# Kernel tuning notes

Measured on AMD Instinct MI355X. Metric: run time of the kernel, lower is better.

The kernel has to match this reference:

```python
import jax, jax.numpy as jnp
from jax import lax

D_MODEL = 1024
BATCH = 8
SEQ = 4096
DEPTH = 2
DEC_BATCH = 32
DEC_SEQ = 32
PAST_LEN = 2048

CHUNK = 64
Q_BLOCK = 128
MIX_WIDTH = D_MODEL
FOX_HEADS = 8
FOX_HEAD_DIM = MIX_WIDTH // 2 // FOX_HEADS
FOX_WIDTH = FOX_HEADS * FOX_HEAD_DIM
MLA_HEADS = 4
MLA_NOPE_DIM = 128
MLA_ROPE_DIM = 64
MLA_V_DIM = MIX_WIDTH // 2 // MLA_HEADS
MLA_WIDTH = MLA_HEADS * MLA_V_DIM
MLA_Q_RANK = 256
MLA_KV_RANK = 128
ROPE_THETA = 10000.0
N_MEM = 256
X_HEADS = 4
X_HEAD_DIM = D_MODEL // X_HEADS
D_FF = 4 * D_MODEL
EPS = 1e-6
FORGET_BIAS = 2.0
IN_SPLITS = [FOX_WIDTH, 2 * FOX_WIDTH, 3 * FOX_WIDTH, 3 * FOX_WIDTH + FOX_HEADS,
             3 * FOX_WIDTH + FOX_HEADS + MLA_Q_RANK,
             3 * FOX_WIDTH + FOX_HEADS + MLA_Q_RANK + MLA_KV_RANK]
IN_COLS = 3 * FOX_WIDTH + FOX_HEADS + MLA_Q_RANK + MLA_KV_RANK + MLA_ROPE_DIM


def rmsnorm(x, g):
    xf = x.astype(jnp.float32)
    y = xf * lax.rsqrt(jnp.mean(jnp.square(xf), axis=-1, keepdims=True) + EPS)
    return (y * g.astype(jnp.float32)).astype(x.dtype)


def rope(x, pos):
    half = x.shape[-1] // 2
    inv = ROPE_THETA ** (-jnp.arange(half, dtype=jnp.float32) / half)
    ang = pos.astype(jnp.float32)[:, None] * inv[None, :]
    shape = (1, x.shape[1]) + (1,) * (x.ndim - 3) + (half,)
    cos = jnp.cos(ang).reshape(shape)
    sin = jnp.sin(ang).reshape(shape)
    xf = x.astype(jnp.float32)
    x1, x2 = xf[..., :half], xf[..., half:]
    return jnp.concatenate([x1 * cos - x2 * sin, x2 * cos + x1 * sin], axis=-1).astype(x.dtype)


def attend(q, k, v, q_pos, k_pos, mask_kind, f_q=None, f_k=None):
    scale = q.shape[-1] ** -0.5
    s = jnp.einsum("bqhd,bkhd->bhqk", q, k).astype(jnp.float32) * scale
    if f_q is not None:
        s = s + (jnp.swapaxes(f_q, 1, 2)[:, :, :, None] - jnp.swapaxes(f_k, 1, 2)[:, :, None, :])
    if mask_kind == "frame":
        allowed = k_pos[None, :] <= q_pos[:, None]
    else:
        allowed = (k_pos[None, :] // CHUNK) <= (q_pos[:, None] // CHUNK)
    s = jnp.where(allowed[None, None], s, -jnp.inf)
    p = jax.nn.softmax(s, axis=-1)
    return jnp.einsum("bhqk,bkhd->bqhd", p.astype(v.dtype), v)


def sweep_attention(q, k, v, q_pos, k_pos, mask_kind, f_q=None, f_k=None):
    b, sq, h, _ = q.shape
    if sq % Q_BLOCK != 0:
        return attend(q, k, v, q_pos, k_pos, mask_kind, f_q, f_k)
    nb = sq // Q_BLOCK

    def to_blocks(a):
        return jnp.moveaxis(a.reshape((b, nb, Q_BLOCK) + a.shape[2:]), 1, 0)

    qb = to_blocks(q)
    pb = q_pos.reshape(nb, Q_BLOCK)
    if f_q is None:
        out = lax.map(lambda a: attend(a[0], k, v, a[1], k_pos, mask_kind), (qb, pb))
    else:
        out = lax.map(lambda a: attend(a[0], k, v, a[1], k_pos, mask_kind, a[2], f_k),
                      (qb, pb, to_blocks(f_q)))
    return jnp.moveaxis(out, 0, 1).reshape(b, sq, h, v.shape[-1])


def memory_kv(mem, g, w_mk, w_mv):
    b, n, _ = mem.shape
    m = rmsnorm(mem, g)
    return ((m @ w_mk).reshape(b, n, X_HEADS, X_HEAD_DIM),
            (m @ w_mv).reshape(b, n, X_HEADS, X_HEAD_DIM))


def cross_attention(h, mk, mv, w_xq, w_xo):
    b, s, _ = h.shape
    q = (h @ w_xq).reshape(b, s, X_HEADS, X_HEAD_DIM)
    sc = jnp.einsum("bqhd,bkhd->bhqk", q, mk).astype(jnp.float32) * (X_HEAD_DIM ** -0.5)
    p = jax.nn.softmax(sc, axis=-1)
    o = jnp.einsum("bhqk,bkhd->bqhd", p.astype(mv.dtype), mv)
    return o.reshape(b, s, X_HEADS * X_HEAD_DIM) @ w_xo


def setup_inputs(seed: int = 0) -> dict:
    key = jax.random.key(seed)
    ks = jax.random.split(key, 28)
    f32 = jnp.float32

    def nrm(i, shape, scale=1.0):
        return jax.random.normal(ks[i], shape, f32) * scale

    def gain(i, shape):
        return 1.0 + 0.1 * nrm(i, shape)

    return {
        "x_prompt": nrm(0, (BATCH, SEQ, D_MODEL)),
        "x_sample": nrm(1, (DEC_BATCH, DEC_SEQ, D_MODEL)),
        "mem_prompt": nrm(2, (BATCH, N_MEM, D_MODEL)),
        "cache_fox_k": nrm(3, (DEPTH, DEC_BATCH, PAST_LEN, FOX_HEADS, FOX_HEAD_DIM)),
        "cache_fox_v": nrm(4, (DEPTH, DEC_BATCH, PAST_LEN, FOX_HEADS, FOX_HEAD_DIM)),
        "cache_fox_logf": jax.nn.log_sigmoid(FORGET_BIAS + nrm(5, (DEPTH, DEC_BATCH, PAST_LEN, FOX_HEADS))),
        "cache_mla_ckv": nrm(6, (DEPTH, DEC_BATCH, PAST_LEN, MLA_KV_RANK)),
        "cache_mla_krope": nrm(7, (DEPTH, DEC_BATCH, PAST_LEN, MLA_ROPE_DIM)),
        "cache_mem_k": nrm(8, (DEPTH, DEC_BATCH, N_MEM, X_HEADS, X_HEAD_DIM)),
        "cache_mem_v": nrm(9, (DEPTH, DEC_BATCH, N_MEM, X_HEADS, X_HEAD_DIM)),
        "norm_mix": gain(10, (DEPTH, D_MODEL)),
        "w_in": nrm(11, (DEPTH, D_MODEL, IN_COLS), D_MODEL ** -0.5),
        "b_forget": FORGET_BIAS + 0.1 * nrm(12, (DEPTH, FOX_HEADS)),
        "mla_q_norm": gain(13, (DEPTH, MLA_Q_RANK)),
        "w_uq": nrm(14, (DEPTH, MLA_Q_RANK, MLA_HEADS * (MLA_NOPE_DIM + MLA_ROPE_DIM)), MLA_Q_RANK ** -0.5),
        "mla_kv_norm": gain(15, (DEPTH, MLA_KV_RANK)),
        "w_ukv": nrm(16, (DEPTH, MLA_KV_RANK, MLA_HEADS * (MLA_NOPE_DIM + MLA_V_DIM)), MLA_KV_RANK ** -0.5),
        "w_out": nrm(17, (DEPTH, MIX_WIDTH, D_MODEL), MIX_WIDTH ** -0.5),
        "norm_cross": gain(18, (DEPTH, D_MODEL)),
        "norm_mem": gain(19, (DEPTH, D_MODEL)),
        "w_xq": nrm(20, (DEPTH, D_MODEL, X_HEADS * X_HEAD_DIM), D_MODEL ** -0.5),
        "w_mk": nrm(21, (DEPTH, D_MODEL, X_HEADS * X_HEAD_DIM), D_MODEL ** -0.5),
        "w_mv": nrm(22, (DEPTH, D_MODEL, X_HEADS * X_HEAD_DIM), D_MODEL ** -0.5),
        "w_xo": nrm(23, (DEPTH, X_HEADS * X_HEAD_DIM, D_MODEL), (X_HEADS * X_HEAD_DIM) ** -0.5),
        "norm_mlp": gain(24, (DEPTH, D_MODEL)),
        "w_up": nrm(25, (DEPTH, D_MODEL, D_FF), D_MODEL ** -0.5),
        "w_down": nrm(26, (DEPTH, D_FF, D_MODEL), D_FF ** -0.5),
        "norm_final": gain(27, (D_MODEL,)),
    }


def reference(x_prompt, x_sample, mem_prompt, cache_fox_k, cache_fox_v, cache_fox_logf,
              cache_mla_ckv, cache_mla_krope, cache_mem_k, cache_mem_v,
              norm_mix, w_in, b_forget, mla_q_norm, w_uq, mla_kv_norm, w_ukv, w_out,
              norm_cross, norm_mem, w_xq, w_mk, w_mv, w_xo, norm_mlp, w_up, w_down, norm_final):

    def mixers(h, pos, l, past):
        b, s, _ = h.shape
        z = h @ w_in[l]
        q_f, k_f, v_f, g_f, c_q, c_kv, k_r = jnp.split(z, IN_SPLITS, axis=-1)
        q_f = q_f.reshape(b, s, FOX_HEADS, FOX_HEAD_DIM)
        k_f = k_f.reshape(b, s, FOX_HEADS, FOX_HEAD_DIM)
        v_f = v_f.reshape(b, s, FOX_HEADS, FOX_HEAD_DIM)
        logf = jax.nn.log_sigmoid((g_f + b_forget[l]).astype(jnp.float32))
        c_kv = rmsnorm(c_kv, mla_kv_norm[l])
        k_r = rope(k_r, pos)
        rows = (k_f, v_f, logf, c_kv, k_r)
        if past is None:
            kf, vf, lf, ckv, kr, k_pos = k_f, v_f, logf, c_kv, k_r, pos
        else:
            pk, pv, plf, pckv, pkr = past
            kf = jnp.concatenate([pk, k_f], axis=1)
            vf = jnp.concatenate([pv, v_f], axis=1)
            lf = jnp.concatenate([plf.astype(jnp.float32), logf], axis=1)
            ckv = jnp.concatenate([pckv, c_kv], axis=1)
            kr = jnp.concatenate([pkr, k_r], axis=1)
            k_pos = jnp.arange(pk.shape[1] + s)
        cum = jnp.cumsum(lf, axis=1)
        fox = sweep_attention(q_f, kf, vf, pos, k_pos, "frame", cum[:, -s:], cum)
        sk = ckv.shape[1]
        q_m = (rmsnorm(c_q, mla_q_norm[l]) @ w_uq[l]).reshape(b, s, MLA_HEADS, MLA_NOPE_DIM + MLA_ROPE_DIM)
        q_m = jnp.concatenate([q_m[..., :MLA_NOPE_DIM], rope(q_m[..., MLA_NOPE_DIM:], pos)], axis=-1)
        kv = (ckv @ w_ukv[l]).reshape(b, sk, MLA_HEADS, MLA_NOPE_DIM + MLA_V_DIM)
        k_m = jnp.concatenate([kv[..., :MLA_NOPE_DIM],
                               jnp.broadcast_to(kr[:, :, None, :], (b, sk, MLA_HEADS, MLA_ROPE_DIM))], axis=-1)
        mla = sweep_attention(q_m, k_m, kv[..., MLA_NOPE_DIM:], pos, k_pos, "chunk")
        mixed = jnp.concatenate([fox.reshape(b, s, FOX_WIDTH), mla.reshape(b, s, MLA_WIDTH)], axis=-1)
        return mixed @ w_out[l], rows

    def layer(x, pos, l, past, mk, mv):
        mix, rows = mixers(rmsnorm(x, norm_mix[l]), pos, l, past)
        x = x + mix
        x = x + cross_attention(rmsnorm(x, norm_cross[l]), mk, mv, w_xq[l], w_xo[l])
        hm = rmsnorm(x, norm_mlp[l])
        x = x + jnp.square(jax.nn.relu(hm @ w_up[l])) @ w_down[l]
        return x, rows

    pos_p = jnp.arange(x_prompt.shape[1])
    pos_s = cache_fox_k.shape[2] + jnp.arange(x_sample.shape[1])
    xp, xs = x_prompt, x_sample
    rows_p, rows_s, mk_p, mv_p = [], [], [], []
    for l in range(DEPTH):
        mk, mv = memory_kv(mem_prompt, norm_mem[l], w_mk[l], w_mv[l])
        xp, rp = layer(xp, pos_p, l, None, mk, mv)
        past = (cache_fox_k[l], cache_fox_v[l], cache_fox_logf[l], cache_mla_ckv[l], cache_mla_krope[l])
        xs, rs = layer(xs, pos_s, l, past, cache_mem_k[l], cache_mem_v[l])
        rows_p.append(rp)
        rows_s.append(rs)
        mk_p.append(mk)
        mv_p.append(mv)

    def stack(rows, i):
        return jnp.stack([r[i] for r in rows])

    y_prompt = rmsnorm(xp, norm_final)
    y_sample = rmsnorm(xs, norm_final)
    return (y_prompt, y_sample,
            stack(rows_p, 0), stack(rows_p, 1), stack(rows_p, 2), stack(rows_p, 3), stack(rows_p, 4),
            jnp.stack(mk_p), jnp.stack(mv_p),
            stack(rows_s, 0), stack(rows_s, 1), stack(rows_s, 2), stack(rows_s, 3), stack(rows_s, 4))
```

## Files before the change

### kernel.hip

```cpp
#include <hip/hip_runtime.h>
#include <hip/hip_cooperative_groups.h>
#include <stdint.h>
#include <string.h>
#include <stdio.h>
namespace cg = cooperative_groups;

#ifndef COOP
#define COOP 1
#endif

#ifndef FOX_KT
#define FOX_KT 128
#endif
#ifndef FOX_PF
#define FOX_PF true
#endif
#ifndef MLA_PF
#define MLA_PF true
#endif
#ifndef LB_MIN
#define LB_MIN 2
#endif
#ifndef BM_BIG
#define BM_BIG 256
#endif
constexpr int NTHR = 512, NWV = 8;
#define DI __device__ __forceinline__
typedef unsigned short u16;
typedef short s16x8 __attribute__((ext_vector_type(8)));
typedef short s16x4 __attribute__((ext_vector_type(4)));
typedef __bf16 bfx8 __attribute__((ext_vector_type(8)));
typedef __bf16 bfx2 __attribute__((ext_vector_type(2)));
typedef float f32x16 __attribute__((ext_vector_type(16)));
typedef float f32x4 __attribute__((ext_vector_type(4)));
typedef float f32x2 __attribute__((ext_vector_type(2)));
typedef unsigned u32x4 __attribute__((ext_vector_type(4)));
typedef unsigned u32x2 __attribute__((ext_vector_type(2)));

constexpr int DM = 1024, NB = 8, SEQ = 4096, NL = 2, DB = 32, DS = 32, PAST = 2048;
constexpr int TP = NB * SEQ;
constexpr int TS = DB * DS;
constexpr int TT = TP + TS;
constexpr int SKS = PAST + DS;
constexpr int KROWS = TP + DB * SKS;
constexpr int INC = 1992, INP = 2048;
constexpr int NMEM = 256, MB = NB + DB;
constexpr int DFF = 4096;

constexpr size_t O_Y = 0;
constexpr size_t O_FKP = (size_t)TT * DM;
constexpr size_t O_FVP = O_FKP + (size_t)NL * TP * 512;
constexpr size_t O_FLP = O_FVP + (size_t)NL * TP * 512;
constexpr size_t O_CKP = O_FLP + (size_t)NL * TP * 8;
constexpr size_t O_KRP = O_CKP + (size_t)NL * TP * 128;
constexpr size_t O_MKP = O_KRP + (size_t)NL * TP * 64;
constexpr size_t O_MVP = O_MKP + (size_t)NL * NB * NMEM * 1024;
constexpr size_t O_FKS = O_MVP + (size_t)NL * NB * NMEM * 1024;
constexpr size_t O_FVS = O_FKS + (size_t)NL * TS * 512;
constexpr size_t O_FLS = O_FVS + (size_t)NL * TS * 512;
constexpr size_t O_CKS = O_FLS + (size_t)NL * TS * 8;
constexpr size_t O_KRS = O_CKS + (size_t)NL * TS * 128;
constexpr size_t O_END = O_KRS + (size_t)NL * TS * 64;

constexpr size_t al256(size_t x) { return (x + 255) / 256 * 256; }
constexpr size_t WE_IN = 0;
constexpr size_t WE_UQ = WE_IN + (size_t)INP * 1024;
constexpr size_t WE_UKV = WE_UQ + (size_t)768 * 256;
constexpr size_t WE_OUT = WE_UKV + (size_t)1024 * 128;
constexpr size_t WE_XQ = WE_OUT + (size_t)1024 * 1024;
constexpr size_t WE_MKV = WE_XQ + (size_t)1024 * 1024;
constexpr size_t WE_XO = WE_MKV + (size_t)2048 * 1024;
constexpr size_t WE_UP = WE_XO + (size_t)1024 * 1024;
constexpr size_t WE_DN = WE_UP + (size_t)4096 * 1024;
constexpr size_t WE_LAYER = WE_DN + (size_t)1024 * 4096;
constexpr size_t WS_WT = 0;
constexpr size_t WS_ROPE = al256(WS_WT + WE_LAYER * 2 * NL);
constexpr size_t WS_ACTA = al256(WS_ROPE + (size_t)4096 * 32 * 8);
constexpr size_t WS_QF = al256(WS_ACTA + (size_t)TT * 1024 * 2);
constexpr size_t WS_FOXK = al256(WS_QF + (size_t)TT * 512 * 2);
constexpr size_t WS_FOXV = al256(WS_FOXK + (size_t)KROWS * 512 * 2);
constexpr size_t WS_CUM = al256(WS_FOXV + (size_t)KROWS * 512 * 2);
constexpr size_t WS_ZC = al256(WS_CUM + (size_t)KROWS * 8 * 4);
constexpr size_t WS_CQN = al256(WS_ZC + (size_t)TT * 448 * 4);
constexpr size_t WS_CKV = al256(WS_CQN + (size_t)TT * 256 * 2);
constexpr size_t WS_KROPE = al256(WS_CKV + (size_t)KROWS * 128 * 2);
constexpr size_t WS_MEMK = al256(WS_KROPE + (size_t)KROWS * 64 * 2);
constexpr size_t WS_MEMV = al256(WS_MEMK + (size_t)NL * MB * NMEM * 1024 * 2);
constexpr size_t WS_HMEM = al256(WS_MEMV + (size_t)NL * MB * NMEM * 1024 * 2);
constexpr size_t WS_R1 = al256(WS_HMEM + (size_t)NL * NB * NMEM * 1024 * 2);
constexpr size_t R1_KV = 0;
constexpr size_t R1_QM = al256((size_t)KROWS * 1024 * 2);
constexpr size_t R1_U = 0;
constexpr size_t R1_XQ = 0;
constexpr size_t WS_BAR = al256(WS_R1 + (size_t)TT * 4096 * 2);
constexpr size_t WS_CTR = WS_BAR + 3456 * 4;
constexpr size_t WS_END = al256(WS_CTR + 4 * 256);
static_assert(R1_QM + (size_t)TT * 768 * 2 <= (size_t)TT * 4096 * 2, "R1 overflow");

constexpr int SMEM_BYTES = 131072;

struct Params {
  const float* in[28];
  float* out;
  char* ws;
  int wv;
  int pad;
};

DI int get_bid() { int t = blockIdx.x; asm volatile("" : "+s"(t)); return t; }
DI int get_nblk() { int t = gridDim.x; asm volatile("" : "+s"(t)); return t; }
DI int lane_id() { return (int)__builtin_amdgcn_mbcnt_hi(~0u, __builtin_amdgcn_mbcnt_lo(~0u, 0u)); }
DI int get_tid(int wv) { int t = (wv << 6) | lane_id(); asm volatile("" : "+v"(t)); return t; }
DI unsigned pk2(float a, float b) { f32x2 v = {a, b}; return __builtin_bit_cast(unsigned, __builtin_convertvector(v, bfx2)); }
DI u16 f2bf(float a) { return (u16)(pk2(a, 0.f) & 0xffffu); }
DI f32x16 mfma(s16x8 a, s16x8 b, f32x16 c) {
  return __builtin_amdgcn_mfma_f32_32x32x16_bf16(__builtin_bit_cast(bfx8, a), __builtin_bit_cast(bfx8, b), c, 0, 0, 0);
}
DI int crow(int i, int h) { return (i & 3) + 8 * (i >> 2) + 4 * h; }
DI float wave_sum(float v) {
#pragma unroll
  for (int m = 32; m >= 1; m >>= 1) v += __shfl_xor(v, m);
  return v;
}
DI float xhalf_max(float v) {
  auto rr = __builtin_amdgcn_permlane32_swap(__float_as_uint(v), __float_as_uint(v), false, false);
  return fmaxf(__uint_as_float(rr[0]), __uint_as_float(rr[1]));
}
DI float xhalf_sum(float v) {
  auto rr = __builtin_amdgcn_permlane32_swap(__float_as_uint(v), __float_as_uint(v), false, false);
  return __uint_as_float(rr[0]) + __uint_as_float(rr[1]);
}
DI int tok_krow(int tok) {
  if (tok < TP) return tok;
  const int s = tok - TP;
  return TP + (s >> 5) * SKS + PAST + (s & 31);
}
DI int tok_pos(int tok) { return tok < TP ? (tok & (SEQ - 1)) : PAST + ((tok - TP) & 31); }

enum { EPI_IN = 0, EPI_MEM, EPI_UQ, EPI_KV, EPI_RESID, EPI_XQ, EPI_UP, EPI_RESID0 };

template <int EPI, int MI>
DI void epilogue(const Params& P, int l, f32x16 (&acc)[MI][2], int mw, int nw, int r, int h) {
  float* out = P.out;
  char* ws = P.ws;
  if constexpr (EPI == EPI_IN) {
    u16* qf = (u16*)(ws + WS_QF);
    u16* fk = (u16*)(ws + WS_FOXK);
    u16* fv = (u16*)(ws + WS_FOXV);
    float* zc = (float*)(ws + WS_ZC);
    const float* bfg = P.in[12] + l * 8;
#pragma unroll
    for (int mi = 0; mi < MI; mi++) {
#pragma unroll
      for (int i = 0; i < 16; i++) {
        const int row = mw + mi * 32 + crow(i, h);
        const int kr = tok_krow(row);
        const bool isp = row < TP;
        const size_t orow = isp ? ((size_t)l * TP + row) : ((size_t)l * TS + (row - TP));
#pragma unroll
        for (int ni = 0; ni < 2; ni++) {
          const int col = nw + ni * 32 + r;
          const float v = acc[mi][ni][i];
          if (col < 512) {
            qf[(size_t)row * 512 + col] = f2bf(v);
          } else if (col < 1024) {
            const int c = col - 512;
            out[(isp ? O_FKP : O_FKS) + orow * 512 + c] = v;
            fk[(size_t)kr * 512 + c] = f2bf(v);
          } else if (col < 1536) {
            const int c = col - 1024;
            out[(isp ? O_FVP : O_FVS) + orow * 512 + c] = v;
            fv[(size_t)kr * 512 + c] = f2bf(v);
          } else if (col < 1544) {
            const int c = col - 1536;
            const float g = v + bfg[c];
            const float ls = fminf(g, 0.f) - __logf(1.f + __expf(-fabsf(g)));
            out[(isp ? O_FLP : O_FLS) + orow * 8 + c] = ls;
          } else if (col < INC) {
            zc[(size_t)row * 448 + (col - 1544)] = v;
          }
        }
      }
    }
  } else if constexpr (EPI == EPI_MEM) {
    u16* mk = (u16*)(ws + WS_MEMK);
    u16* mv = (u16*)(ws + WS_MEMV);
#pragma unroll
    for (int mi = 0; mi < MI; mi++) {
#pragma unroll
      for (int i = 0; i < 16; i++) {
        const int row = mw + mi * 32 + crow(i, h);
#pragma unroll
        for (int ni = 0; ni < 2; ni++) {
          const int col = nw + ni * 32 + r;
          const float v = acc[mi][ni][i];
          const int c = col & 1023;
          const size_t oidx = ((size_t)l * (NB * NMEM) + row) * 1024 + c;
          const size_t bidx = ((size_t)l * (MB * NMEM) + row) * 1024 + c;
          if (col < 1024) { out[O_MKP + oidx] = v; mk[bidx] = f2bf(v); }
          else { out[O_MVP + oidx] = v; mv[bidx] = f2bf(v); }
        }
      }
    }
  } else if constexpr (EPI == EPI_UQ) {
    u16* qm = (u16*)(ws + WS_R1 + R1_QM);
    const f32x2* rt = (const f32x2*)(ws + WS_ROPE);
    const bool isrope = (nw % 192) == 128;
#pragma unroll
    for (int mi = 0; mi < MI; mi++) {
#pragma unroll
      for (int i = 0; i < 16; i++) {
        const int row = mw + mi * 32 + crow(i, h);
        float x1 = acc[mi][0][i], x2 = acc[mi][1][i];
        if (isrope) {
          const f32x2 cs = rt[tok_pos(row) * 32 + r];
          const float o1 = x1 * cs[0] - x2 * cs[1];
          const float o2 = x2 * cs[0] + x1 * cs[1];
          x1 = o1; x2 = o2;
        }
        qm[(size_t)row * 768 + nw + r] = f2bf(x1);
        qm[(size_t)row * 768 + nw + 32 + r] = f2bf(x2);
      }
    }
  } else if constexpr (EPI == EPI_KV || EPI == EPI_XQ || EPI == EPI_UP) {
    u16* dst; int ld;
    if constexpr (EPI == EPI_KV) { dst = (u16*)(ws + WS_R1 + R1_KV); ld = 1024; }
    else if constexpr (EPI == EPI_XQ) { dst = (u16*)(ws + WS_R1 + R1_XQ); ld = 1024; }
    else { dst = (u16*)(ws + WS_R1 + R1_U); ld = DFF; }
    const bool odd = r & 1;
    const int colb = nw + (r & ~1);
#pragma unroll
    for (int mi = 0; mi < MI; mi++) {
#pragma unroll
      for (int i = 0; i < 16; i += 2) {
        const int row = mw + mi * 32 + crow(i, h) + (odd ? 1 : 0);
#pragma unroll
        for (int ni = 0; ni < 2; ni++) {
          float v0 = acc[mi][ni][i], v1 = acc[mi][ni][i + 1];
          if constexpr (EPI == EPI_UP) { v0 = fmaxf(v0, 0.f); v0 = v0 * v0; v1 = fmaxf(v1, 0.f); v1 = v1 * v1; }
          const float send = odd ? v0 : v1;
          const float recv = __int_as_float(__builtin_amdgcn_mov_dpp(__float_as_int(send), 0xB1, 0xF, 0xF, true));
          const unsigned w = odd ? pk2(recv, v1) : pk2(v0, recv);
          *(unsigned*)(dst + (size_t)row * ld + colb + ni * 32) = w;
        }
      }
    }
  } else if constexpr (EPI == EPI_RESID || EPI == EPI_RESID0) {
#pragma unroll
    for (int mi = 0; mi < MI; mi++) {
#pragma unroll
      for (int i = 0; i < 16; i++) {
        const int row = mw + mi * 32 + crow(i, h);
#pragma unroll
        for (int ni = 0; ni < 2; ni++) {
          unsafeAtomicAdd(out + (size_t)row * DM + nw + ni * 32 + r, EPI == EPI_RESID0 ? acc[mi][ni][i] * 0.f : acc[mi][ni][i]);
        }
      }
    }
  }
}

enum { MASK_NONE = 0, MASK_FRAME = 1, MASK_CHUNK = 2 };
struct AttnJob {
  const u16* Q; int ldq;
  const u16* K1; int ldk1;
  const u16* K2; int ldk2;
  const u16* V; int ldv;
  u16* O; int ldo;
  const float* cq;
  const float* ck;
  int nq, Sk, qpos0;
  float scale_log2;
  int wv;
};

template <int DQK, int D1, int DVT, int MASK, bool BIAS, bool PREFETCH, int LDQ, int LDK1, int LDK2, int LDV, int LDO, int KT, bool KSPLIT = false>
DI void attn_block(const AttnJob& J, char* smem) {
  constexpr int KP = DQK * 2 + 16;
  constexpr int VP = DVT * 2;
  constexpr int CV = DVT / 8;
  constexpr int NKK = DQK / 16, NDV = DVT / 32;
  constexpr float LOG2E = 1.4426950408889634f;
  char* Ks = smem;
  char* Vs = smem + KT * KP;
  float* cks = (float*)(smem + KT * KP + KT * VP);
  const int tid = get_tid(J.wv), wave = tid >> 6, lane = tid & 63, r = lane & 31, h = lane >> 5;
  const int wq0 = KSPLIT ? 0 : wave * 32;
  const bool active = wq0 < J.nq;
  const int qi = wq0 + r;
  const int qpos = J.qpos0 + qi;
  const int wqmax = J.qpos0 + wq0 + 31;
  const int qmax = J.qpos0 + J.nq - 1;
  const int ntk = (J.Sk + KT - 1) / KT;
  int nt = ntk;
  if (MASK != MASK_NONE) { const int t2 = qmax / KT + 1; nt = t2 < ntk ? t2 : ntk; }

  s16x8 qf[NKK];
  {
    const u16* qp = J.Q + (size_t)qi * LDQ + h * 8;
#pragma unroll
    for (int kk = 0; kk < NKK; kk++) {
      if (active) qf[kk] = *(const s16x8*)(qp + kk * 16);
      else { s16x8 z = {0, 0, 0, 0, 0, 0, 0, 0}; qf[kk] = z; }
    }
  }

  f32x16 o[NDV];
#pragma unroll
  for (int d = 0; d < NDV; d++)
#pragma unroll
    for (int i = 0; i < 16; i++) o[d][i] = 0.f;
  float m_run = -1e30f, l_run = 0.f;

  constexpr int CK1 = D1 / 8, CK2 = (DQK - D1) / 8;
  constexpr int RP1 = NTHR / CK1, NP1 = KT / RP1;
  constexpr int RP2 = CK2 ? NTHR / (CK2 ? CK2 : 1) : 64, NP2 = CK2 ? KT / RP2 : 0;
  constexpr int RPV = NTHR / CV, NPV = KT / RPV;
  u32x4 rk1[NP1], rk2[NP2 ? NP2 : 1], rv[NPV];
  float rck = 0.f;
  const int tq = (lane & 15) >> 2, tp = lane & 3, tblk = (lane >> 4) & 1;
  const int vswz = (DVT >= 128) ? tq : (tq >> 1);
  const int r1 = tid / CK1, c1 = tid % CK1;
  const int r2 = CK2 ? tid / (CK2 ? CK2 : 1) : 0, c2 = CK2 ? tid % (CK2 ? CK2 : 1) : 0;
  const int r3 = tid / CV, c3 = tid % CV;
  const unsigned k1o = (unsigned)(r1 * LDK1 + c1 * 8) * 2u;
  const unsigned k2o = (unsigned)(r2 * LDK2 + c2 * 8) * 2u;
  const unsigned vo = (unsigned)(r3 * LDV + c3 * 8) * 2u;
  const int k1so = r1 * KP + c1 * 16;
  const int k2so = r2 * KP + D1 * 2 + c2 * 16;
  const int vsw = (DVT >= 128) ? (r3 & 3) : ((r3 >> 1) & 1);
  const int vso = KT * KP + r3 * VP + (((c3 >> 2) ^ vsw) * 64) + (c3 & 3) * 16;
  const int vro = KT * KP + (4 * h + tq) * VP + (16 * tblk + 4 * tp) * 2;
  const int kro = r * KP + h * 16;

  auto load_tile = [&](int j) {
    const int kb = j * KT;
#pragma unroll
    for (int i = 0; i < NP1; i++) {
      u32x4 v = {0u, 0u, 0u, 0u};
      if (kb + r1 + i * RP1 < J.Sk) v = *(const u32x4*)((const char*)(J.K1 + (size_t)(kb + i * RP1) * LDK1) + k1o);
      rk1[i] = v;
    }
#pragma unroll
    for (int i = 0; i < NP2; i++) {
      u32x4 v = {0u, 0u, 0u, 0u};
      if (kb + r2 + i * RP2 < J.Sk) v = *(const u32x4*)((const char*)(J.K2 + (size_t)(kb + i * RP2) * LDK2) + k2o);
      rk2[i] = v;
    }
#pragma unroll
    for (int i = 0; i < NPV; i++) {
      u32x4 v = {0u, 0u, 0u, 0u};
      if (kb + r3 + i * RPV < J.Sk) v = *(const u32x4*)((const char*)(J.V + (size_t)(kb + i * RPV) * LDV) + vo);
      rv[i] = v;
    }
    if (BIAS) {
      if (tid < KT) { const int key = kb + tid; rck = key < J.Sk ? -J.ck[(size_t)key * 8] * LOG2E : 0.f; }
    }
  };
  auto store_tile = [&]() {
    int a1 = k1so, a2 = k2so, a3 = vso;
    asm volatile("" : "+v"(a1), "+v"(a2), "+v"(a3));
#pragma unroll
    for (int i = 0; i < NP1; i++) *(u32x4*)(smem + a1 + i * RP1 * KP) = rk1[i];
#pragma unroll
    for (int i = 0; i < NP2; i++) *(u32x4*)(smem + a2 + i * RP2 * KP) = rk2[i];
#pragma unroll
    for (int i = 0; i < NPV; i++) *(u32x4*)(smem + a3 + i * RPV * VP) = rv[i];
    if (BIAS) { if (tid < KT) cks[tid] = rck; }
  };

  if (PREFETCH) load_tile(0);
  for (int j = 0; j < nt; j++) {
    __syncthreads();
    if (!PREFETCH) load_tile(j);
    store_tile();
    __syncthreads();
    if (PREFETCH) { if (j + 1 < nt) load_tile(j + 1); }
    const bool need = active && (MASK == MASK_NONE || j * KT <= wqmax);
    if (need) {
      int kro_l = kro, vro_l = vro;
      asm volatile("" : "+v"(kro_l), "+v"(vro_l));
      const char* krd = smem + kro_l;
      const bool needmask = (MASK == MASK_FRAME && j * KT + KT - 1 > J.qpos0 + wq0) || (j * KT + KT - 1 >= J.Sk);
      const int dq = (MASK == MASK_FRAME ? min(qpos, J.Sk - 1) : J.Sk - 1) - j * KT - 4 * h;
#pragma unroll
      for (int hb = 0; hb < KT / 32; hb++) {
        if (KSPLIT && hb != J.wv) continue;
        if (MASK == MASK_FRAME && j * KT + hb * 32 > wqmax) continue;
        f32x16 p;
#pragma unroll
        for (int i = 0; i < 16; i++) p[i] = 0.f;
#pragma unroll
        for (int kk = 0; kk < NKK; kk++) {
          const s16x8 kf = *(const s16x8*)(krd + hb * 32 * KP + kk * 32);
          p = mfma(kf, qf[kk], p);
        }
        if (BIAS) {
#pragma unroll
          for (int g = 0; g < 4; g++) {
            const f32x4 c0 = *(const f32x4*)(cks + hb * 32 + 8 * g + 4 * h);
#pragma unroll
            for (int e = 0; e < 4; e++) p[4 * g + e] = fmaf(p[4 * g + e], J.scale_log2, c0[e]);
          }
        } else {
#pragma unroll
          for (int i = 0; i < 16; i++) p[i] *= J.scale_log2;
        }
// ... 258 lines not shown
  const int tid = get_tid(P.wv), lane = tid & 63;
  const int gw = get_bid() * NWV + (tid >> 6), nw = get_nblk() * NWV;
  u16* h = (u16*)(P.ws + WS_ACTA);
  for (int row = gw; row < TT; row += 4 * nw) {
    const int nv = (TT - row + nw - 1) / nw;
    rms_rows<4, false>(P.out + (size_t)row * 1024, (size_t)nw * 1024, nv < 4 ? nv : 4, g, h + (size_t)row * 1024, (size_t)nw * 1024, lane);
  }
  if (cache_layer >= 0) {
    const int l = cache_layer;
    cvt_job(P.in[3] + (size_t)l * DB * PAST * 512, (u16*)(P.ws + WS_FOXK) + (size_t)TP * 512, DB, (size_t)PAST * 512, (size_t)PAST * 512, (size_t)SKS * 512, P.wv);
    cvt_job(P.in[4] + (size_t)l * DB * PAST * 512, (u16*)(P.ws + WS_FOXV) + (size_t)TP * 512, DB, (size_t)PAST * 512, (size_t)PAST * 512, (size_t)SKS * 512, P.wv);
    cvt_job(P.in[6] + (size_t)l * DB * PAST * 128, (u16*)(P.ws + WS_CKV) + (size_t)TP * 128, DB, (size_t)PAST * 128, (size_t)PAST * 128, (size_t)SKS * 128, P.wv);
    cvt_job(P.in[7] + (size_t)l * DB * PAST * 64, (u16*)(P.ws + WS_KROPE) + (size_t)TP * 64, DB, (size_t)PAST * 64, (size_t)PAST * 64, (size_t)SKS * 64, P.wv);
  }
}

DI void phase_final(const Params& P) {
  const int tid = get_tid(P.wv), lane = tid & 63;
  const int gw = get_bid() * NWV + (tid >> 6), nw = get_nblk() * NWV;
  const float* g = P.in[27];
  for (int row = gw; row < TT; row += 4 * nw) {
    const int nv = (TT - row + nw - 1) / nw;
    rms_rows<4, true>(P.out + (size_t)row * 1024, (size_t)nw * 1024, nv < 4 ? nv : 4, g, P.out + (size_t)row * 1024, (size_t)nw * 1024, lane);
  }
}

DI void phase_post(const Params& P, int l, char* smem) {
  const int tid = get_tid(P.wv), lane = tid & 63;
  const int gw = get_bid() * NWV + (tid >> 6), nw = get_nblk() * NWV;
  const float* zc = (const float*)(P.ws + WS_ZC);
  u16* cqn = (u16*)(P.ws + WS_CQN);
  u16* ckv = (u16*)(P.ws + WS_CKV);
  u16* krp = (u16*)(P.ws + WS_KROPE);
  const f32x2* rt = (const f32x2*)(P.ws + WS_ROPE);
  const float* gq = P.in[13] + l * 256;
  const float* gkv = P.in[15] + l * 128;
  for (int tok0 = gw; tok0 < TT; tok0 += 4 * nw) {
    f32x4 vq[4]; f32x2 vk[4]; float vr[4];
#pragma unroll
    for (int j = 0; j < 4; j++) {
      const int tk = tok0 + j * nw;
      const float* z = zc + (size_t)(tk < TT ? tk : tok0) * 448;
      vq[j] = *(const f32x4*)(z + lane * 4);
      vk[j] = *(const f32x2*)(z + 256 + lane * 2);
      vr[j] = z[384 + lane];
    }
    const f32x4 ggq = *(const f32x4*)(gq + lane * 4);
    const f32x2 ggk = *(const f32x2*)(gkv + lane * 2);
#pragma unroll
    for (int j = 0; j < 4; j++) {
      const int tok = tok0 + j * nw;
      if (tok >= TT) break;
      const bool isp = tok < TP;
      const size_t orow = isp ? ((size_t)l * TP + tok) : ((size_t)l * TS + (tok - TP));
      const int kr = tok_krow(tok);
      {
        const f32x4 v = vq[j];
        const float ss = wave_sum(v[0] * v[0] + v[1] * v[1] + v[2] * v[2] + v[3] * v[3]);
        const float rs = rsqrtf(ss * (1.f / 256.f) + 1e-6f);
        u32x2 w;
        w[0] = pk2(v[0] * rs * ggq[0], v[1] * rs * ggq[1]);
        w[1] = pk2(v[2] * rs * ggq[2], v[3] * rs * ggq[3]);
        *(u32x2*)(cqn + (size_t)tok * 256 + lane * 4) = w;
      }
      {
        const f32x2 v = vk[j];
        const float ss = wave_sum(v[0] * v[0] + v[1] * v[1]);
        const float rs = rsqrtf(ss * (1.f / 128.f) + 1e-6f);
        f32x2 o; o[0] = v[0] * rs * ggk[0]; o[1] = v[1] * rs * ggk[1];
        *(f32x2*)(P.out + (isp ? O_CKP : O_CKS) + orow * 128 + lane * 2) = o;
        *(unsigned*)(ckv + (size_t)kr * 128 + lane * 2) = pk2(o[0], o[1]);
      }
      {
        const float x = vr[j];
        const float y = __shfl_xor(x, 32);
        const f32x2 cs = rt[tok_pos(tok) * 32 + (lane & 31)];
        const float o = (lane < 32) ? (x * cs[0] - y * cs[1]) : (x * cs[0] + y * cs[1]);
        P.out[(isp ? O_KRP : O_KRS) + orow * 64 + lane] = o;
        krp[(size_t)kr * 64 + lane] = f2bf(o);
      }
    }
  }
  float* cum = (float*)(P.ws + WS_CUM);
  float* wtot = (float*)smem;
  const int wave = tid >> 6;
  for (int it = get_bid(); it < NB + DB; it += get_nblk()) {
    const bool isp = it < NB;
    const int b = isp ? it : it - NB;
    const int ppt = isp ? 16 : 9;
    const int npos = isp ? SEQ : SKS;
    const float* srcA; const float* srcB; int nA;
    size_t krow0;
    if (isp) { srcA = P.out + O_FLP + ((size_t)l * TP + (size_t)b * SEQ) * 8; srcB = srcA; nA = SEQ; krow0 = (size_t)b * SEQ; }
    else {
      srcA = P.in[5] + ((size_t)l * DB + b) * PAST * 8;
      srcB = P.out + O_FLS + ((size_t)l * TS + (size_t)b * DS) * 8 - (size_t)PAST * 8;
      nA = PAST; krow0 = (size_t)TP + (size_t)b * SKS;
    }
    const int p0 = tid * ppt;
    f32x4 va[16], vb[16];
#pragma unroll
    for (int j = 0; j < 16; j++) {
      const int p = p0 + j;
      f32x4 z = {0.f, 0.f, 0.f, 0.f};
      va[j] = z; vb[j] = z;
      if (j < ppt && p < npos) {
        const float* s = (p < nA ? srcA : srcB) + (size_t)p * 8;
        va[j] = *(const f32x4*)s; vb[j] = *(const f32x4*)(s + 4);
      }
    }
#pragma unroll
    for (int j = 1; j < 16; j++) { va[j] += va[j - 1]; vb[j] += vb[j - 1]; }
    f32x4 ta = va[15], tb = vb[15];
#pragma unroll
    for (int d = 1; d < 64; d <<= 1) {
#pragma unroll
      for (int e = 0; e < 4; e++) {
        const float ua = __shfl_up(ta[e], d), ub = __shfl_up(tb[e], d);
        if (lane >= d) { ta[e] += ua; tb[e] += ub; }
      }
    }
    __syncthreads();
    if (lane == 63) { *(f32x4*)(wtot + wave * 8) = ta; *(f32x4*)(wtot + wave * 8 + 4) = tb; }
    __syncthreads();
    f32x4 pa = ta - va[15], pb = tb - vb[15];
    for (int w2 = 0; w2 < wave; w2++) { pa += *(const f32x4*)(wtot + w2 * 8); pb += *(const f32x4*)(wtot + w2 * 8 + 4); }
#pragma unroll
    for (int j = 0; j < 16; j++) {
      const int p = p0 + j;
      if (j < ppt && p < npos) {
        float* d = cum + (krow0 + p) * 8;
        *(f32x4*)d = va[j] + pa; *(f32x4*)(d + 4) = vb[j] + pb;
      }
    }
  }
}

template <int EPI>
DI void gemm_phase(const Params& P, int l, const u16* __restrict__ A, int lda, const u16* __restrict__ Bt, int ldb, int K, int M, int N,
                   char* smem, int& rot) {
  constexpr int MI = 4;
  constexpr int STAGE = 32768;
  constexpr int NSLOT = SMEM_BYTES / STAGE;
  constexpr int DEPTH = NSLOT - 1;
  constexpr int GPS = 4;
  static_assert(NSLOT == 4, "ring waits are written for 4 slots");
  const int tid = get_tid(P.wv), wave = tid >> 6, lane = tid & 63, r = lane & 31, h = lane >> 5;
  const int wm = wave >> 2, wn = wave & 3;
  const int TM = M >> 8, TN = N >> 8;
  const int ntiles = TM * TN;
  const int G = get_nblk();
  const int bid = get_bid();
  const bool xmap = (G == 256);
  int t0, tstep;
  if (xmap) {
    const int nun = (ntiles + 31) >> 5;
    const int xs = (bid + 8 - (rot & 7)) & 7;
    t0 = xs * 32 + (bid >> 3); tstep = 256;
    rot += nun;
  } else {
    t0 = (bid + G - (rot % G)) % G; tstep = G;
    rot += ntiles;
  }
  const int nk = K >> 5;
  constexpr bool SPLITK = (EPI == EPI_RESID || EPI == EPI_RESID0);
  const bool sk = SPLITK && xmap && (TN == 4) && (((TM * nk) & 63) == 0);
  const int skS = (TM * nk) >> 6;
  const int sknt = (bid >> 3) & 3;
  const int p_begin = sk ? ((bid & 7) * 8 + (bid >> 5)) * skS : t0;
  const int p_end = sk ? p_begin + skS : ntiles;
  if (p_begin >= p_end) return;
  const int lrow = tid >> 2, lc = tid & 3;
  const int pc = (lc ^ ((tid >> 4) & 3)) * 8;
  const int sw = (r >> 2) & 3;
  const int xo0 = ((0 + h) ^ sw) * 16, xo1 = ((2 + h) ^ sw) * 16;
  const int aro = (wm * 128 + r) * 64, bro = 16384 + (wn * 64 + r) * 64;
  auto tile_of = [&](int t, int& m0, int& n0) { const int mt = t / TN; m0 = mt << 8; n0 = (t - mt * TN) << 8; };
  auto issue = [&](int m0, int n0, int ks, int slot) {
    const u16* ag = A + (size_t)(m0 + lrow) * lda + pc + ks * 32;
    const u16* bg = Bt + (size_t)(n0 + lrow) * ldb + pc + ks * 32;
    char* dst = smem + slot * STAGE + tid * 16;
#pragma unroll
    for (int i = 0; i < 2; i++)
      __builtin_amdgcn_global_load_lds((const unsigned*)(ag + (size_t)i * 128 * lda), (__attribute__((address_space(3))) unsigned*)(dst + i * 8192), 16, 0, 0);
#pragma unroll
    for (int i = 0; i < 2; i++)
      __builtin_amdgcn_global_load_lds((const unsigned*)(bg + (size_t)i * 128 * ldb), (__attribute__((address_space(3))) unsigned*)(dst + 16384 + i * 8192), 16, 0, 0);
  };
  auto unit_at = [&](int p, int& m0, int& n0, int& kb, int& nkk) {
    if (sk) { const int mt = p / nk; kb = p - mt * nk; const int rem = p_end - p; nkk = (nk - kb) < rem ? (nk - kb) : rem; m0 = mt << 8; n0 = sknt << 8; }
    else { tile_of(p, m0, n0); kb = 0; nkk = nk; }
  };
  int t = p_begin, m0, n0, kb, nkk;
  unit_at(t, m0, n0, kb, nkk);
  int ti = p_begin, ki = 0, mi0 = m0, ni0 = n0, kbi = kb, nki = nkk;
  bool idone = false;
  int pend = 0;
  unsigned g = 0;
  asm volatile("s_waitcnt vmcnt(0) lgkmcnt(0)" ::: "memory");
  __builtin_amdgcn_s_barrier();
#pragma unroll 1
  for (int s = 0; s < DEPTH; s++) {
    if (!idone) {
      issue(mi0, ni0, kbi + ki, (g + pend) % NSLOT);
      pend++;
      if (++ki == nki) { ki = 0; ti = sk ? ti + nki : ti + tstep; if (ti < p_end) unit_at(ti, mi0, ni0, kbi, nki); else idone = true; }
    }
  }
  while (true) {
    f32x16 acc[MI][2];
#pragma unroll
    for (int a = 0; a < MI; a++)
#pragma unroll
      for (int b = 0; b < 2; b++)
#pragma unroll
        for (int i = 0; i < 16; i++) acc[a][b][i] = 0.f;
    s16x8 a2[MI], b2, b3;
    {
      const s16x8 z = {0, 0, 0, 0, 0, 0, 0, 0};
#pragma unroll
      for (int i = 0; i < MI; i++) a2[i] = z;
      b2 = z; b3 = z;
    }
#pragma unroll 1
    for (int kt = 0; kt < nkk; kt++) {
      if (pend >= 3) asm volatile("s_waitcnt vmcnt(%0)" ::"n"(2 * GPS) : "memory");
      else if (pend == 2) asm volatile("s_waitcnt vmcnt(%0)" ::"n"(GPS) : "memory");
      else asm volatile("s_waitcnt vmcnt(0)" ::: "memory");
      asm volatile("" ::: "memory");
      __builtin_amdgcn_s_waitcnt(0xC07F);
      __builtin_amdgcn_s_barrier();
      asm volatile("" ::: "memory");
      if (!idone) {
        issue(mi0, ni0, kbi + ki, (g + pend) % NSLOT);
        if (++ki == nki) { ki = 0; ti = sk ? ti + nki : ti + tstep; if (ti < p_end) unit_at(ti, mi0, ni0, kbi, nki); else idone = true; }
      } else {
        pend--;
      }
      const char* sb = smem + (g % NSLOT) * STAGE;
      g++;
      s16x8 a[MI];
#pragma unroll
      for (int i = 0; i < MI; i++) a[i] = *(const s16x8*)(sb + aro + i * 32 * 64 + xo0);
      const s16x8 b0 = *(const s16x8*)(sb + bro + xo0);
      const s16x8 b1 = *(const s16x8*)(sb + bro + 32 * 64 + xo0);
      if (kt > 0) {
#pragma unroll
        for (int i = 0; i < MI; i++) { acc[i][0] = mfma(a2[i], b2, acc[i][0]); acc[i][1] = mfma(a2[i], b3, acc[i][1]); }
      }
#pragma unroll
      for (int i = 0; i < MI; i++) a2[i] = *(const s16x8*)(sb + aro + i * 32 * 64 + xo1);
      b2 = *(const s16x8*)(sb + bro + xo1);
      b3 = *(const s16x8*)(sb + bro + 32 * 64 + xo1);
#pragma unroll
      for (int i = 0; i < MI; i++) { acc[i][0] = mfma(a[i], b0, acc[i][0]); acc[i][1] = mfma(a[i], b1, acc[i][1]); }
    }
#pragma unroll
    for (int i = 0; i < MI; i++) { acc[i][0] = mfma(a2[i], b2, acc[i][0]); acc[i][1] = mfma(a2[i], b3, acc[i][1]); }
    epilogue<EPI, MI>(P, l, acc, m0 + wm * 128, n0 + wn * 64, r, h);
    t = sk ? t + nkk : t + tstep;
    if (t >= p_end) break;
    unit_at(t, m0, n0, kb, nkk);
  }
  asm volatile("s_waitcnt vmcnt(0) lgkmcnt(0)" ::: "memory");
}

DI int next_item(unsigned* ctr, char* smem, int wv) {
  volatile int* slot = (volatile int*)(smem + SMEM_BYTES - 16);
  __syncthreads();
  if (wv == 0 && lane_id() == 0) *slot = (int)__hip_atomic_fetch_add(ctr, 1u, __ATOMIC_RELAXED, __HIP_MEMORY_SCOPE_AGENT);
  __syncthreads();
  return *slot;
}

DI void phase_attn(const Params& P, int l, char* smem) {
  const u16* qf = (const u16*)(P.ws + WS_QF);
  const u16* fk = (const u16*)(P.ws + WS_FOXK);
  const u16* fv = (const u16*)(P.ws + WS_FOXV);
  const float* cum = (const float*)(P.ws + WS_CUM);
  const u16* qm = (const u16*)(P.ws + WS_R1 + R1_QM);
  const u16* kv = (const u16*)(P.ws + WS_R1 + R1_KV);
  const u16* krp = (const u16*)(P.ws + WS_KROPE);
  u16* mixed = (u16*)(P.ws + WS_ACTA);
  constexpr float LOG2E = 1.4426950408889634f;
  const int total = 384 + 16 * 96;
  unsigned* ctr = (unsigned*)(P.ws + WS_CTR) + (l * 2 + 0) * 64;
  for (int t = next_item(ctr, smem, P.wv); t < total; t = next_item(ctr, smem, P.wv)) {
    bool isfox, issample; int b, hd, qb = 0;
    if (t < 128) { isfox = false; issample = true; b = t >> 2; hd = t & 3; }
    else if (t < 384) { isfox = true; issample = true; const int u = t - 128; b = u >> 3; hd = u & 7; }
    else {
      const int u = t - 384; const int grp = u / 96; int w = u % 96; qb = 15 - grp; issample = false;
      if (w < 32) { isfox = false; b = w >> 2; hd = w & 3; }
      else { w -= 32; isfox = true; b = w >> 3; hd = w & 7; }
    }
    AttnJob J;
    J.wv = P.wv;
    size_t tok0, krow0;
    if (issample) { tok0 = (size_t)TP + (size_t)b * DS; krow0 = (size_t)TP + (size_t)b * SKS; J.nq = DS; J.Sk = SKS; J.qpos0 = PAST; }
    else { tok0 = (size_t)b * SEQ + (size_t)qb * 256; krow0 = (size_t)b * SEQ; J.nq = 256; J.Sk = SEQ; J.qpos0 = qb * 256; }
    if (isfox) {
      J.Q = qf + tok0 * 512 + hd * 64; J.ldq = 512;
      J.K1 = fk + krow0 * 512 + hd * 64; J.ldk1 = 512; J.K2 = J.K1; J.ldk2 = 512;
      J.V = fv + krow0 * 512 + hd * 64; J.ldv = 512;
      J.O = mixed + tok0 * 1024 + hd * 64; J.ldo = 1024;
      J.cq = cum + (krow0 + (size_t)J.qpos0) * 8 + hd;
      J.ck = cum + krow0 * 8 + hd;
      J.scale_log2 = 0.125f * LOG2E;
      if (issample) attn_block<64, 64, 64, MASK_FRAME, true, FOX_PF, 512, 512, 512, 512, 1024, 256, true>(J, smem);
      else attn_block<64, 64, 64, MASK_FRAME, true, FOX_PF, 512, 512, 512, 512, 1024, FOX_KT>(J, smem);
    } else {
      J.Q = qm + tok0 * 768 + hd * 192; J.ldq = 768;
      J.K1 = kv + krow0 * 1024 + hd * 256; J.ldk1 = 1024;
      J.K2 = krp + krow0 * 64; J.ldk2 = 64;
      J.V = kv + krow0 * 1024 + hd * 256 + 128; J.ldv = 1024;
      J.O = mixed + tok0 * 1024 + 512 + hd * 128; J.ldo = 1024;
      J.cq = nullptr; J.ck = nullptr;
      J.scale_log2 = 0.07216878364870322f * LOG2E;
      if (issample) attn_block<192, 128, 128, MASK_CHUNK, false, MLA_PF, 768, 1024, 64, 1024, 1024, 128, true>(J, smem);
      else attn_block<192, 128, 128, MASK_CHUNK, false, MLA_PF, 768, 1024, 64, 1024, 1024, 64>(J, smem);
    }
  }
}

DI void phase_cross(const Params& P, int l, char* smem) {
  const u16* xq = (const u16*)(P.ws + WS_R1 + R1_XQ);
  const u16* mk = (const u16*)(P.ws + WS_MEMK) + (size_t)l * MB * NMEM * 1024;
  const u16* mv = (const u16*)(P.ws + WS_MEMV) + (size_t)l * MB * NMEM * 1024;
  u16* xo = (u16*)(P.ws + WS_ACTA);
  constexpr float LOG2E = 1.4426950408889634f;
  const int nsamp = DB * 4 * 2;
  const int total = nsamp + 128 * 4 * 2;
  unsigned* ctr = (unsigned*)(P.ws + WS_CTR) + (l * 2 + 1) * 64;
  for (int t = next_item(ctr, smem, P.wv); t < total; t = next_item(ctr, smem, P.wv)) {
    AttnJob J;
    J.wv = P.wv;
    size_t tok0; int mb, hd, half;
    if (t < nsamp) { const int b = t >> 3; hd = (t >> 1) & 3; half = t & 1; tok0 = (size_t)TP + (size_t)b * DS; mb = NB + b; J.nq = DS; }
    else { const int u = t - nsamp; const int qbk = u >> 3; hd = (u >> 1) & 3; half = u & 1; tok0 = (size_t)qbk * 256; mb = qbk >> 4; J.nq = 256; }
    J.Sk = NMEM; J.qpos0 = 0;
    J.Q = xq + tok0 * 1024 + hd * 256; J.ldq = 1024;
    J.K1 = mk + (size_t)mb * NMEM * 1024 + hd * 256; J.ldk1 = 1024; J.K2 = J.K1; J.ldk2 = 1024;
    J.V = mv + (size_t)mb * NMEM * 1024 + hd * 256 + half * 128; J.ldv = 1024;
    J.O = xo + tok0 * 1024 + hd * 256 + half * 128; J.ldo = 1024;
    J.cq = nullptr; J.ck = nullptr;
    J.scale_log2 = 0.0625f * LOG2E;
    attn_block<256, 256, 128, MASK_NONE, false, false, 1024, 1024, 1024, 1024, 1024, 64>(J, smem);
  }
}

#define XB_TMO      128
#define XB_XCNT(j)  (256  + 64 * (j))
#define XB_XSUB(j)  (1280 + 64 * (j))
#define XB_XGEN(j)  (2304 + 64 * (j))
#define XB_TOP      3328
#define XB_TOPGEN   3392
#define XCD_BAR_WORDS 3456
#define XB_SPIN_CAP (1u << 20)
DI unsigned xb_ld(unsigned* p) { return __hip_atomic_load(p, __ATOMIC_RELAXED, __HIP_MEMORY_SCOPE_AGENT); }
DI unsigned xb_add(unsigned* p, unsigned v) { return __hip_atomic_fetch_add(p, v, __ATOMIC_RELAXED, __HIP_MEMORY_SCOPE_AGENT); }
DI unsigned xb_xcc_id() { return (unsigned)__builtin_amdgcn_s_getreg((3 << 11) | 20) & 0xFu; }
#define XB_SPIN(cond, bar) do { unsigned _sp = 0; while (cond) { __builtin_amdgcn_s_sleep(1); \
    if ((++_sp & 255u) == 0u) { if (xb_ld(&(bar)[XB_TMO])) break; if (_sp > XB_SPIN_CAP) { atomicAdd(&(bar)[XB_TMO], 1u); break; } } } } while (0)
DI void xb_census(unsigned* bar, unsigned x, unsigned& nloc, unsigned& nx) {
  const unsigned G = gridDim.x;
  unsigned sum, cnt, mine, sp = 0u;
  for (;;) {
    sum = 0u; cnt = 0u; mine = 0u;
#pragma unroll
    for (unsigned j = 0; j < 16; ++j) { const unsigned c = xb_ld(&bar[XB_XCNT(j)]); sum += c; cnt += (c > 0u) ? 1u : 0u; mine = (j == x) ? c : mine; }
    if (sum == G) break;
    __builtin_amdgcn_s_sleep(1);
    if ((++sp & 255u) == 0u) { if (xb_ld(&bar[XB_TMO])) break; if (sp > XB_SPIN_CAP) { atomicAdd(&bar[XB_TMO], 1u); break; } }
  }
  nloc = mine > 0u ? mine : 1u; nx = cnt > 0u ? cnt : 1u;
}
DI void xcd_barrier(unsigned* bar, unsigned x, unsigned nloc, unsigned nx, int wv) {
  asm volatile("s_waitcnt vmcnt(0)" ::: "memory");
  __syncthreads();
  if (wv == 0 && lane_id() == 0) {
    __builtin_amdgcn_s_waitcnt(0);
    const unsigned old = xb_add(&bar[XB_XSUB(x)], 1u);
    const unsigned gen = old / nloc;
    if (old + 1u == (gen + 1u) * nloc) {
      __builtin_amdgcn_fence(__ATOMIC_RELEASE, "agent");
      asm volatile("s_waitcnt vmcnt(0)" ::: "memory");
      const unsigned og = xb_add(&bar[XB_TOP], 1u);
      const unsigned tg = og / nx;
      if (og + 1u == (tg + 1u) * nx) xb_add(&bar[XB_TOPGEN], 1u);
      else XB_SPIN(xb_ld(&bar[XB_TOPGEN]) == tg, bar);
      __builtin_amdgcn_fence(__ATOMIC_ACQUIRE, "agent");
      xb_add(&bar[XB_XGEN(x)], 1u);
      asm volatile("s_waitcnt vmcnt(0)" ::: "memory");
    } else {
      XB_SPIN(xb_ld(&bar[XB_XGEN(x)]) == gen, bar);
      __builtin_amdgcn_fence(__ATOMIC_ACQUIRE, "agent");
      asm volatile("s_waitcnt vmcnt(0)" ::: "memory");
    }
  }
  __syncthreads();
}

constexpr int NPHASE = 2 + 13 * NL;

DI void run_phase(const Params& P, int ph, char* smem, bool dup = false) {
  if (ph == 0) { phase_prep(P, smem); return; }
  if (ph == NPHASE - 1) { phase_final(P); return; }
  const int l = (ph - 1) / 13, k = (ph - 1) % 13;
  char* ws = P.ws;
  const u16* actA = (const u16*)(ws + WS_ACTA);
  int rot = 0;
  switch (k) {
    case 0: phase_norm(P, P.in[10] + l * 1024, l); break;
    case 1:
      gemm_phase<EPI_IN>(P, l, actA, 1024, wt_ptr(P, l, WE_IN), 1024, 1024, TT, INP, smem, rot);
// ... 77 lines not shown
```

Before: 5.492 ms.

## Split leftover GEMM tail tiles into column halves across idle blocks

When the number of 256x256 output tiles leaves a partial final wave of at most 128 tiles, those remainder tiles are split into two 128-column halves. Each half goes to a separate block, so up to twice as many blocks share the tail wave. Each half-tile block still loads the full 256-wide B stage, uses only its half, and accumulates into one N-fragment. This is meant to cut tail-wave imbalance in the non-split-K GEMMs. The cost is redundant A loads, a wasted half of each B load, and an extra barrier before the tail.

```diff
diff --git a/kernel.hip b/kernel.hip
--- a/kernel.hip
+++ b/kernel.hip
@@ -139,8 +139,8 @@
 
 enum { EPI_IN = 0, EPI_MEM, EPI_UQ, EPI_KV, EPI_RESID, EPI_XQ, EPI_UP, EPI_RESID0 };
 
-template <int EPI, int MI>
-DI void epilogue(const Params& P, int l, f32x16 (&acc)[MI][2], int mw, int nw, int r, int h) {
+template <int EPI, int MI, int NI = 2>
+DI void epilogue(const Params& P, int l, f32x16 (&acc)[MI][NI], int mw, int nw, int r, int h) {
   float* out = P.out;
   char* ws = P.ws;
   if constexpr (EPI == EPI_IN) {
@@ -158,7 +158,7 @@
         const bool isp = row < TP;
         const size_t orow = isp ? ((size_t)l * TP + row) : ((size_t)l * TS + (row - TP));
 #pragma unroll
-        for (int ni = 0; ni < 2; ni++) {
+        for (int ni = 0; ni < NI; ni++) {
           const int col = nw + ni * 32 + r;
           const float v = acc[mi][ni][i];
           if (col < 512) {
@@ -191,7 +191,7 @@
       for (int i = 0; i < 16; i++) {
         const int row = mw + mi * 32 + crow(i, h);
 #pragma unroll
-        for (int ni = 0; ni < 2; ni++) {
+        for (int ni = 0; ni < NI; ni++) {
           const int col = nw + ni * 32 + r;
           const float v = acc[mi][ni][i];
           const int c = col & 1023;
@@ -235,7 +235,7 @@
       for (int i = 0; i < 16; i += 2) {
         const int row = mw + mi * 32 + crow(i, h) + (odd ? 1 : 0);
 #pragma unroll
-        for (int ni = 0; ni < 2; ni++) {
+        for (int ni = 0; ni < NI; ni++) {
           float v0 = acc[mi][ni][i], v1 = acc[mi][ni][i + 1];
           if constexpr (EPI == EPI_UP) { v0 = fmaxf(v0, 0.f); v0 = v0 * v0; v1 = fmaxf(v1, 0.f); v1 = v1 * v1; }
           const float send = odd ? v0 : v1;
@@ -252,7 +252,7 @@
       for (int i = 0; i < 16; i++) {
         const int row = mw + mi * 32 + crow(i, h);
 #pragma unroll
-        for (int ni = 0; ni < 2; ni++) {
+        for (int ni = 0; ni < NI; ni++) {
           unsafeAtomicAdd(out + (size_t)row * DM + nw + ni * 32 + r, EPI == EPI_RESID0 ? acc[mi][ni][i] * 0.f : acc[mi][ni][i]);
         }
       }
@@ -817,6 +817,7 @@
   const int G = get_nblk();
   const int bid = get_bid();
   const bool xmap = (G == 256);
+  const int hsel = (bid + 256 - ((rot * 64) & 255)) & 255;
   int t0, tstep;
   if (xmap) {
     const int nun = (ntiles + 31) >> 5;
@@ -832,9 +833,11 @@
   const bool sk = SPLITK && xmap && (TN == 4) && (((TM * nk) & 63) == 0);
   const int skS = (TM * nk) >> 6;
   const int sknt = (bid >> 3) & 3;
+  constexpr bool HALFOK = (EPI == EPI_IN || EPI == EPI_XQ || EPI == EPI_UP || EPI == EPI_KV || EPI == EPI_MEM);
+  int nfull = ntiles, hR = 0;
+  if (HALFOK && xmap) { const int fr = ntiles >> 8; const int R = ntiles - (fr << 8); if (R > 0 && R <= 128) { nfull = fr << 8; hR = R; } }
   const int p_begin = sk ? ((bid & 7) * 8 + (bid >> 5)) * skS : t0;
-  const int p_end = sk ? p_begin + skS : ntiles;
-  if (p_begin >= p_end) return;
+  const int p_end = sk ? p_begin + skS : nfull;
   const int lrow = tid >> 2, lc = tid & 3;
   const int pc = (lc ^ ((tid >> 4) & 3)) * 8;
   const int sw = (r >> 2) & 3;
@@ -856,6 +859,7 @@
     if (sk) { const int mt = p / nk; kb = p - mt * nk; const int rem = p_end - p; nkk = (nk - kb) < rem ? (nk - kb) : rem; m0 = mt << 8; n0 = sknt << 8; }
     else { tile_of(p, m0, n0); kb = 0; nkk = nk; }
   };
+  if (p_begin < p_end) {
   int t = p_begin, m0, n0, kb, nkk;
   unit_at(t, m0, n0, kb, nkk);
   int ti = p_begin, ki = 0, mi0 = m0, ni0 = n0, kbi = kb, nki = nkk;
@@ -926,6 +930,49 @@
     t = sk ? t + nkk : t + tstep;
     if (t >= p_end) break;
     unit_at(t, m0, n0, kb, nkk);
+  }
+  }
+  if constexpr (HALFOK) {
+    if (hR > 0 && hsel < 2 * hR) {
+      int m0, n0;
+      tile_of(nfull + (hsel >> 1), m0, n0);
+      const int half = hsel & 1;
+      const int broh = 16384 + (half * 128 + wn * 32 + r) * 64;
+      asm volatile("s_waitcnt vmcnt(0) lgkmcnt(0)" ::: "memory");
+      __builtin_amdgcn_s_barrier();
+      int pend = 0, ki = 0;
+      unsigned g = 0;
+#pragma unroll 1
+      for (int s = 0; s < DEPTH; s++) { if (ki < nk) { issue(m0, n0, ki, (g + pend) % NSLOT); ki++; pend++; } }
+      f32x16 acc1[MI][1];
+#pragma unroll
+      for (int a = 0; a < MI; a++)
+#pragma unroll
+        for (int i = 0; i < 16; i++) acc1[a][0][i] = 0.f;
+#pragma unroll 1
+      for (int kt = 0; kt < nk; kt++) {
+        if (pend >= 3) asm volatile("s_waitcnt vmcnt(%0)" ::"n"(2 * GPS) : "memory");
+        else if (pend == 2) asm volatile("s_waitcnt vmcnt(%0)" ::"n"(GPS) : "memory");
+        else asm volatile("s_waitcnt vmcnt(0)" ::: "memory");
+        asm volatile("" ::: "memory");
+        __builtin_amdgcn_s_waitcnt(0xC07F);
+        __builtin_amdgcn_s_barrier();
+        asm volatile("" ::: "memory");
+        if (ki < nk) { issue(m0, n0, ki, (g + pend) % NSLOT); ki++; } else pend--;
+        const char* sb = smem + (g % NSLOT) * STAGE;
+        g++;
+        s16x8 a[MI], a2[MI];
+#pragma unroll
+        for (int i = 0; i < MI; i++) { a[i] = *(const s16x8*)(sb + aro + i * 32 * 64 + xo0); a2[i] = *(const s16x8*)(sb + aro + i * 32 * 64 + xo1); }
+        const s16x8 b0 = *(const s16x8*)(sb + broh + xo0);
+        const s16x8 b2 = *(const s16x8*)(sb + broh + xo1);
+#pragma unroll
+        for (int i = 0; i < MI; i++) acc1[i][0] = mfma(a[i], b0, acc1[i][0]);
+#pragma unroll
+        for (int i = 0; i < MI; i++) acc1[i][0] = mfma(a2[i], b2, acc1[i][0]);
+      }
+      epilogue<EPI, MI, 1>(P, l, acc1, m0 + wm * 128, n0 + half * 128 + wn * 32, r, h);
+    }
   }
   asm volatile("s_waitcnt vmcnt(0) lgkmcnt(0)" ::: "memory");
 }
```

Result: no change. 5.401 ms (-1.7%).
